# Optimization experiments

Hardware: AMD Instinct MI355X
Metric: run time of the kernel (lower is better)

Reference implementation:

```python
"""Hybrid streaming-encoder trunk: 4 interleaved layers alternating between a
multi-scale causal pooling mixer (PoolFormer style, layers 0 and 2) and a chunked
spatial-gating MLP mixer (gMLP style, layers 1 and 3). Every layer is followed by
a 4-head cross-attention into 256 memory tokens and a squared-ReLU channel MLP.
Pre-RMSNorm before every sub-layer, plain residual adds, one final RMSNorm.

Inputs:  x   (BATCH, SEQ, D_MODEL) float32
         mem (BATCH, N_MEM, D_MODEL) float32
         plus per-layer parameters (see setup_inputs)
Output:  (BATCH, SEQ, D_MODEL)
"""
import jax, jax.numpy as jnp
from jax import lax

D_MODEL = 1024
BATCH = 16
SEQ = 4096
DEPTH = 4

CHUNK = 64
N_MIXERS = 2
POOL_WINDOWS = (2, 4, 8, 16)
N_POOL_GROUPS = len(POOL_WINDOWS)
POOL_GROUP_DIM = D_MODEL // N_POOL_GROUPS
SGU_BLOCK = 128
SGU_GROUPS = 4
SGU_DIM = D_MODEL
SGU_GROUP_DIM = SGU_DIM // SGU_GROUPS
N_MEM = 256
MEM_HEADS = 4
MEM_HEAD_DIM = D_MODEL // MEM_HEADS
D_FF = 4 * D_MODEL
EPS = 1e-6
N_A_LAYERS = (DEPTH + 1) // 2
N_B_LAYERS = DEPTH // 2


def rmsnorm(x, g):
    xf = x.astype(jnp.float32)
    y = xf * lax.rsqrt(jnp.mean(xf * xf, axis=-1, keepdims=True) + EPS)
    return (y * g.astype(jnp.float32)).astype(x.dtype)


def layernorm(x, g, b):
    xf = x.astype(jnp.float32)
    mu = jnp.mean(xf, axis=-1, keepdims=True)
    var = jnp.mean(jnp.square(xf - mu), axis=-1, keepdims=True)
    y = (xf - mu) * lax.rsqrt(var + EPS)
    return (y * g.astype(jnp.float32) + b.astype(jnp.float32)).astype(x.dtype)


def pool_mixer(h, w_grp, scale):
    """Multi-scale trailing-mean pooling minus identity, per-group linear map,
    per-channel scale. h: (B,S,D); w_grp: (G,Dg,Dg); scale: (D,)."""
    B, S, D = h.shape
    hf = h.astype(jnp.float32)
    cs = jnp.pad(jnp.cumsum(hf, axis=1), ((0, 0), (1, 0), (0, 0)))
    csg = cs.reshape(B, S + 1, N_POOL_GROUPS, POOL_GROUP_DIM)
    hg = hf.reshape(B, S, N_POOL_GROUPS, POOL_GROUP_DIM)
    t = jnp.arange(S)
    outs = []
    for g, w in enumerate(POOL_WINDOWS):
        c = csg[:, :, g]
        lo = jnp.maximum(t + 1 - w, 0)
        count = jnp.minimum(t + 1, w).astype(jnp.float32)
        mean = (c[:, t + 1] - c[:, lo]) / count[None, :, None]
        outs.append(mean - hg[:, :, g])
    pooled = jnp.stack(outs, axis=2)
    mixed = jnp.einsum('bsgc,gcd->bsgd', pooled, w_grp.astype(jnp.float32)).reshape(B, S, D)
    return (mixed * scale.astype(jnp.float32)).astype(h.dtype)


def sgu_mask():
    """Chunk-causal mask inside a 128-position block: p may read q iff
    chunk(q) <= chunk(p) (diagonal included)."""
    p = jnp.arange(SGU_BLOCK)
    return (p[:, None] // CHUNK) >= (p[None, :] // CHUNK)


def sgu_mixer(h, w_in, ln_g, ln_b, w_s, b_s, w_out):
    """gMLP spatial gating: z = gelu(h W_in) = [u, v]; v = LN(v);
    s = W_s v + b (per head group, within 128-position blocks); out = (u*s) W_out.
    w_in: (D,2*SGU_DIM); w_s: (G,128,128); b_s: (G,128); w_out: (SGU_DIM,D)."""
    B, S, D = h.shape
    z = jax.nn.gelu(h @ w_in)
    u, v = jnp.split(z, 2, axis=-1)
    v = layernorm(v, ln_g, ln_b)
    nblk = S // SGU_BLOCK
    v = v.reshape(B, nblk, SGU_BLOCK, SGU_GROUPS, SGU_GROUP_DIM)
    ws = jnp.where(sgu_mask()[None], w_s, jnp.zeros_like(w_s))
    s = jnp.einsum('gpq,bnqgc->bnpgc', ws, v) + b_s.T[None, None, :, :, None]
    s = s.reshape(B, S, SGU_DIM)
    return (u * s) @ w_out


def mem_attention(h, m, w_q, w_kv, w_o):
    """4-head cross-attention from frames into memory tokens.
    h: (B,S,D); m: (B,N_MEM,D)."""
    B, S, D = h.shape
    q = (h @ w_q).reshape(B, S, MEM_HEADS, MEM_HEAD_DIM)
    k, v = jnp.split(m @ w_kv, 2, axis=-1)
    k = k.reshape(B, N_MEM, MEM_HEADS, MEM_HEAD_DIM)
    v = v.reshape(B, N_MEM, MEM_HEADS, MEM_HEAD_DIM)
    scores = jnp.einsum('bshd,bnhd->bhsn', q, k).astype(jnp.float32) * (MEM_HEAD_DIM ** -0.5)
    p = jax.nn.softmax(scores, axis=-1).astype(v.dtype)
    o = jnp.einsum('bhsn,bnhd->bshd', p, v).reshape(B, S, D)
    return o @ w_o


def squared_relu_mlp(h, w1, w2):
    return jnp.square(jax.nn.relu(h @ w1)) @ w2


def setup_inputs(seed: int = 0) -> dict:
    key = jax.random.key(seed)
    ks = jax.random.split(key, 24)
    f32 = jnp.float32

    def nrm(k, shape, scale):
        return jax.random.normal(k, shape, f32) * scale

    def gain(k, shape):
        return 1.0 + 0.05 * jax.random.normal(k, shape, f32)

    out_scale = 0.5
    return {
        "x": jax.random.normal(ks[0], (BATCH, SEQ, D_MODEL), f32),
        "mem": jax.random.normal(ks[1], (BATCH, N_MEM, D_MODEL), f32),
        "norm_mix_g": gain(ks[2], (DEPTH, D_MODEL)),
        "norm_mem_g": gain(ks[3], (DEPTH, D_MODEL)),
        "norm_memkv_g": gain(ks[4], (DEPTH, D_MODEL)),
        "norm_ffn_g": gain(ks[5], (DEPTH, D_MODEL)),
        "final_norm_g": gain(ks[6], (D_MODEL,)),
        "pool_w": nrm(ks[7], (N_A_LAYERS, N_POOL_GROUPS, POOL_GROUP_DIM, POOL_GROUP_DIM), POOL_GROUP_DIM ** -0.5),
        "pool_scale": 0.5 + 0.05 * jax.random.normal(ks[8], (N_A_LAYERS, D_MODEL), f32),
        "sgu_w_in": nrm(ks[9], (N_B_LAYERS, D_MODEL, 2 * SGU_DIM), D_MODEL ** -0.5),
        "sgu_ln_g": gain(ks[10], (N_B_LAYERS, SGU_DIM)),
        "sgu_ln_b": nrm(ks[11], (N_B_LAYERS, SGU_DIM), 0.02),
        "sgu_w_s": nrm(ks[12], (N_B_LAYERS, SGU_GROUPS, SGU_BLOCK, SGU_BLOCK), 0.5 * SGU_BLOCK ** -0.5),
        "sgu_b_s": gain(ks[13], (N_B_LAYERS, SGU_GROUPS, SGU_BLOCK)),
        "sgu_w_out": nrm(ks[14], (N_B_LAYERS, SGU_DIM, D_MODEL), out_scale * SGU_DIM ** -0.5),
        "mem_w_q": nrm(ks[15], (DEPTH, D_MODEL, D_MODEL), D_MODEL ** -0.5),
        "mem_w_kv": nrm(ks[16], (DEPTH, D_MODEL, 2 * D_MODEL), D_MODEL ** -0.5),
        "mem_w_o": nrm(ks[17], (DEPTH, D_MODEL, D_MODEL), out_scale * D_MODEL ** -0.5),
        "ffn_w1": nrm(ks[18], (DEPTH, D_MODEL, D_FF), D_MODEL ** -0.5),
        "ffn_w2": nrm(ks[19], (DEPTH, D_FF, D_MODEL), out_scale * D_FF ** -0.5),
    }


def reference(x, mem, norm_mix_g, norm_mem_g, norm_memkv_g, norm_ffn_g, final_norm_g,
              pool_w, pool_scale, sgu_w_in, sgu_ln_g, sgu_ln_b, sgu_w_s, sgu_b_s, sgu_w_out,
              mem_w_q, mem_w_kv, mem_w_o, ffn_w1, ffn_w2):
    for i in range(DEPTH):
        h = rmsnorm(x, norm_mix_g[i])
        j = i // N_MIXERS
        if i % N_MIXERS == 0:
            x = x + pool_mixer(h, pool_w[j], pool_scale[j])
        else:
            x = x + sgu_mixer(h, sgu_w_in[j], sgu_ln_g[j], sgu_ln_b[j],
                              sgu_w_s[j], sgu_b_s[j], sgu_w_out[j])
        h = rmsnorm(x, norm_mem_g[i])
        m = rmsnorm(mem, norm_memkv_g[i])
        x = x + mem_attention(h, m, mem_w_q[i], mem_w_kv[i], mem_w_o[i])
        h = rmsnorm(x, norm_ffn_g[i])
        x = x + squared_relu_mlp(h, ffn_w1[i], ffn_w2[i])
    return rmsnorm(x, final_norm_g)
```

## Files before the change

kernel.hip:

```cpp
#include <hip/hip_runtime.h>
#include <hip/hip_cooperative_groups.h>
#include <cstdio>
#include <cstdint>
namespace cg = cooperative_groups;

#ifndef MK_SINGLE
#define MK_SINGLE 1
#endif

#define LAS __attribute__((address_space(3)))
typedef unsigned short bf16_t;
typedef short bf16x8 __attribute__((ext_vector_type(8)));
typedef float f32x4 __attribute__((ext_vector_type(4)));
typedef float f32x2 __attribute__((ext_vector_type(2)));
typedef float f32x16 __attribute__((ext_vector_type(16)));
typedef unsigned u32x4 __attribute__((ext_vector_type(4)));
typedef unsigned u32x2 __attribute__((ext_vector_type(2)));

constexpr int D = 1024, BATCH = 16, SEQ = 4096, DEPTH = 4, FF = 4096, NMEM = 256;
constexpr int M = BATCH * SEQ;
constexpr int MR = BATCH * NMEM;
constexpr float EPS = 1e-6f;
constexpr float QSCALE = 0.0625f * 1.4426950408889634f;

constexpr size_t MiB = 1u << 20;
constexpr size_t WS_H = 0, WS_T1 = 0, WS_O = 128 * MiB, WS_Z = 256 * MiB;
constexpr size_t WS_XB = 512 * MiB;
constexpr size_t WS_KALL = 640 * MiB, WS_VTALL = 672 * MiB, WS_MEMB = 704 * MiB;
constexpr size_t WS_SSQ0 = 712 * MiB, WS_SSQ1 = 716 * MiB, WS_VSTAT = 720 * MiB, WS_RSTDMEM = 728 * MiB;
constexpr size_t WS_CTL = 730 * MiB, CTL_BYTES = 16384;
constexpr size_t WS_WQ = 736 * MiB, WS_WO = 744 * MiB, WS_W1 = 752 * MiB, WS_W2 = 784 * MiB, WS_WK = 816 * MiB, WS_WV = 824 * MiB;
constexpr size_t WS_WIN = 832 * MiB, WS_WOUT = 840 * MiB, WS_PW = 844 * MiB, WS_END = 845 * MiB;

constexpr int LDS_BYTES = 147456;

struct Params {
    const float* in[20];
    float* out;
    unsigned char* ws;
    int ph_lo, ph_hi;
};

__device__ __forceinline__ unsigned cvt_pk_bf16(float lo, float hi) { unsigned r; asm volatile("v_cvt_pk_bf16_f32 %0, %1, %2" : "=v"(r) : "v"(lo), "v"(hi)); return r; }
__device__ __forceinline__ float wave_sum(float v) {
#pragma unroll
    for (int o = 1; o < 64; o <<= 1) v += __shfl_xor(v, o);
    return v;
}
__device__ __forceinline__ float gelu_tanh(float x) {
    const float y = 0.7978845608028654f * (x + 0.044715f * x * x * x);
    const float e = __builtin_amdgcn_exp2f(-2.0f * 1.4426950408889634f * y);
    return x * __builtin_amdgcn_rcpf(1.0f + e);
}

namespace pg8 {
constexpr int BM = 256, BK = 64, HALF = 128, HTB = HALF * BK * 2, STAGE_BYTES = 8 * HTB, NXCD = 8, WGM = 8;
__host__ __device__ __forceinline__ int lds_byte(int r, int c) { const int st = (r >> 4) * 2 + (c >> 5), rr = r & 15, cc = c & 31, ob = rr * 64 + cc * 2; return st * 1024 + (ob ^ (((ob >> 9) & 1) << 5)); }
__host__ __device__ __forceinline__ void stage_rc(int b, int& R, int& C) { const int st = b / 1024, sb = b % 1024, swz = sb ^ (((sb >> 9) & 1) << 5); R = (st >> 1) * 16 + swz / 64; C = (st & 1) * 32 + (swz % 64) / 2; }
__host__ __device__ __forceinline__ int perm32(int rho) { const int n = rho >> 4, i = rho & 15; return 8 * (i >> 2) + 4 * n + (i & 3); }

struct Unit { int pm, pn; };
struct Gemm { const bf16_t* A; const bf16_t* Bt; int M, N, K, lda, ldb, acol; };

struct StaticOrder {
    int nM, nN, nwg, G, c;
    __device__ void init(int M_, int N_, int G_, int c_) { nM = M_ / BM; nN = N_ / BM; nwg = nM * nN; G = G_; c = c_; }
    __device__ bool next(int i, Unit& u) const {
        const long L = (long)i * G + c; if (L >= nwg) return false;
        int wgid = (int)L; { const int q = nwg / NXCD, r = nwg % NXCD, xcd = wgid % NXCD, off = wgid / NXCD; wgid = (xcd < r ? xcd * (q + 1) : r * (q + 1) + (xcd - r) * q) + off; }
        const int nig = WGM * nN, gid = wgid / nig, fm = gid * WGM, gsz = (nM - fm) < WGM ? (nM - fm) : WGM;
        u.pm = fm + ((wgid % nig) % gsz); u.pn = (wgid % nig) / gsz; return true;
    }
};

__device__ __forceinline__ float rstd_from_slots(const float* ssq, int row, int fq) {
    const f32x4 v = *(const f32x4*)(ssq + (size_t)row * 16 + fq * 4);
    float s = (v[0] + v[1]) + (v[2] + v[3]);
    s += __shfl_xor(s, 16); s += __shfl_xor(s, 32);
    return __builtin_amdgcn_rsqf(s * (1.0f / 1024.0f) + EPS);
}

template <int MODE> struct EpiAct {
    bf16_t* O; int ldc; const float* ssq; float scale; const float* rvec; float* vstat;
    __device__ __forceinline__ void operator()(const f32x4 (&acc)[2][2][4][2], const Unit& u, int wr, int wc, int fr, int fq) const {
        const int row0 = u.pm * BM + wr * 64 + fr, col0 = u.pn * BM + wc * 32 + 8 * fq;
        f32x4 cs[2][2];
        if (MODE == 3) {
#pragma unroll
            for (int bj = 0; bj < 2; ++bj) { cs[bj][0] = *(const f32x4*)(rvec + col0 + bj * HALF); cs[bj][1] = *(const f32x4*)(rvec + col0 + bj * HALF + 4); }
        }
#pragma unroll
        for (int ai = 0; ai < 2; ++ai)
#pragma unroll
            for (int m = 0; m < 4; ++m) {
                const int row = row0 + ai * HALF + m * 16;
                float rs = 1.f;
                if (MODE == 0 || MODE == 1 || MODE == 2) rs = rstd_from_slots(ssq, row, fq);
                if (MODE == 0) rs *= scale;
                if (MODE == 4) rs = rvec[row];
                bf16_t* rowp = O + (size_t)row * ldc + col0;
                float s1 = 0.f, s2 = 0.f;
#pragma unroll
                for (int bj = 0; bj < 2; ++bj) {
                    f32x4 v0 = acc[ai][bj][m][0] * rs, v1 = acc[ai][bj][m][1] * rs;
                    if (MODE == 3) { v0 = acc[ai][bj][m][0] * cs[bj][0]; v1 = acc[ai][bj][m][1] * cs[bj][1]; }
                    if (MODE == 1) {
#pragma unroll
                        for (int j = 0; j < 4; ++j) { const float a = v0[j] > 0.f ? v0[j] : 0.f, b = v1[j] > 0.f ? v1[j] : 0.f; v0[j] = a * a; v1[j] = b * b; }
                    }
                    if (MODE == 2) {
#pragma unroll
                        for (int j = 0; j < 4; ++j) { v0[j] = gelu_tanh(v0[j]); v1[j] = gelu_tanh(v1[j]); }
#pragma unroll
                        for (int j = 0; j < 4; ++j) { s1 += v0[j] + v1[j]; s2 += v0[j] * v0[j] + v1[j] * v1[j]; }
                    }
                    u32x4 w; w.x = cvt_pk_bf16(v0[0], v0[1]); w.y = cvt_pk_bf16(v0[2], v0[3]); w.z = cvt_pk_bf16(v1[0], v1[1]); w.w = cvt_pk_bf16(v1[2], v1[3]);
                    *(u32x4*)(rowp + bj * HALF) = w;
                }
                if (MODE == 2) {
                    s1 += __shfl_xor(s1, 16); s1 += __shfl_xor(s1, 32); s2 += __shfl_xor(s2, 16); s2 += __shfl_xor(s2, 32);
                    if (u.pn >= 4 && fq == 0) { vstat[(size_t)row * 32 + (u.pn - 4) * 4 + wc] = s1; vstat[(size_t)row * 32 + 16 + (u.pn - 4) * 4 + wc] = s2; }
                }
            }
    }
};
template <bool F32IN> struct EpiResid {
    const float* xin; bf16_t* xb; float* ssq;
    __device__ __forceinline__ void operator()(const f32x4 (&acc)[2][2][4][2], const Unit& u, int wr, int wc, int fr, int fq) const {
        const int row0 = u.pm * BM + wr * 64 + fr, col0 = u.pn * BM + wc * 32 + 8 * fq;
#pragma unroll
        for (int ai = 0; ai < 2; ++ai)
#pragma unroll
            for (int m = 0; m < 4; ++m) {
                const int row = row0 + ai * HALF + m * 16; const size_t off = (size_t)row * D + col0;
                float ss = 0.f;
#pragma unroll
                for (int bj = 0; bj < 2; ++bj) {
                    f32x4 a0, a1;
                    if (F32IN) { a0 = *(const f32x4*)(xin + off + bj * HALF); a1 = *(const f32x4*)(xin + off + bj * HALF + 4); }
                    else { const u32x4 r = *(const u32x4*)(xb + off + bj * HALF);
                        a0 = (f32x4){__uint_as_float(r.x << 16), __uint_as_float(r.x & 0xffff0000u), __uint_as_float(r.y << 16), __uint_as_float(r.y & 0xffff0000u)};
                        a1 = (f32x4){__uint_as_float(r.z << 16), __uint_as_float(r.z & 0xffff0000u), __uint_as_float(r.w << 16), __uint_as_float(r.w & 0xffff0000u)}; }
                    const f32x4 v0 = a0 + acc[ai][bj][m][0], v1 = a1 + acc[ai][bj][m][1];
                    u32x4 w; w.x = cvt_pk_bf16(v0[0], v0[1]); w.y = cvt_pk_bf16(v0[2], v0[3]); w.z = cvt_pk_bf16(v1[0], v1[1]); w.w = cvt_pk_bf16(v1[2], v1[3]);
                    *(u32x4*)(xb + off + bj * HALF) = w;
                    const unsigned ww[4] = {w.x, w.y, w.z, w.w};
#pragma unroll
                    for (int j = 0; j < 4; ++j) { const float lo = __uint_as_float(ww[j] << 16), hi = __uint_as_float(ww[j] & 0xffff0000u); ss += lo * lo + hi * hi; }
                }
                ss += __shfl_xor(ss, 16); ss += __shfl_xor(ss, 32);
                if (fq == 0) ssq[(size_t)row * 16 + u.pn * 4 + wc] = ss;
                asm volatile("" ::: "memory");
            }
    }
};

template <class Epi>
__device__ __forceinline__ void gemm_phase(LAS unsigned char* lds, const Gemm g, const StaticOrder& S, const Epi& E) {
    int tid_ = threadIdx.x; asm volatile("" : "+v"(tid_));
    const int tid = tid_, wid = __builtin_amdgcn_readfirstlane(tid >> 6), lane = tid & 63, wr = wid >> 2, wc = wid & 3, fr = lane & 15, fq = lane >> 4;
    const int nt = g.K / BK;
    unsigned voffA[2], voffB[2];
#pragma unroll
    for (int i = 0; i < 2; ++i) { int R, C; stage_rc(tid * 16 + i * 8192, R, C); const int Rb = (R & ~31) + perm32(R & 31);
        voffA[i] = (unsigned)(R * g.lda + C) * 2u; voffB[i] = (unsigned)(Rb * g.ldb + C) * 2u; }
    const size_t kstep = (size_t)(BK * 2);
    const size_t hstepA = (size_t)HALF * g.lda * 2, hstepB = (size_t)HALF * g.ldb * 2;
    const size_t tstepA = 2 * hstepA, tstepB = 2 * hstepB, cstepA = (size_t)g.acol * 2;
    const unsigned ldsw = (unsigned)wid * 1024u;
    const int aoff = lds_byte(wr * 64 + fr, fq * 8), boff = lds_byte(wc * 32 + fr, fq * 8);
#define PG8_SA(b, h) (((b) * 2 + (h)) * HTB)
#define PG8_SB(b, h) ((4 + (b) * 2 + (h)) * HTB)
#define PG8_STAGE(bufoff, gbase, voff) do { _Pragma("unroll") for (int _i = 0; _i < 2; ++_i) \
        __builtin_amdgcn_global_load_lds((const unsigned*)((const char*)(gbase) + (voff)[_i]), (LAS unsigned*)(lds + (bufoff) + ldsw + _i * 8192), 16, 0, 0); } while (0)
#define PG8_LDA(dst, b, h) do { _Pragma("unroll") for (int m = 0; m < 4; ++m) _Pragma("unroll") for (int k = 0; k < 2; ++k) dst[m][k] = *(const LAS bf16x8*)(lds + PG8_SA(b, h) + aoff + m * 2048 + k * 1024); } while (0)
#define PG8_LDB(dst, b, h) do { _Pragma("unroll") for (int n = 0; n < 2; ++n) _Pragma("unroll") for (int k = 0; k < 2; ++k) dst[n][k] = *(const LAS bf16x8*)(lds + PG8_SB(b, h) + boff + n * 2048 + k * 1024); } while (0)
#define PG8_MMA(ai, bj, At, Bt) do { __builtin_amdgcn_s_setprio(1); _Pragma("unroll") for (int m = 0; m < 4; ++m) _Pragma("unroll") for (int n = 0; n < 2; ++n) _Pragma("unroll") for (int k = 0; k < 2; ++k) \
        acc[ai][bj][m][n] = __builtin_amdgcn_mfma_f32_16x16x32_bf16(Bt[n][k], At[m][k], acc[ai][bj][m][n], 0, 0, 0); __builtin_amdgcn_s_setprio(0); } while (0)
#define PG8_WAIT_V(n) asm volatile("s_waitcnt vmcnt(" #n ")" ::: "memory")
#define PG8_WAIT_L(n) asm volatile("s_waitcnt lgkmcnt(" #n ")" ::: "memory")
#define PG8_BAR __builtin_amdgcn_s_barrier()
#define PG8_SCHED __builtin_amdgcn_sched_barrier(0)
    Unit cur, nxt; int ui = 0;
    if (!S.next(0, cur)) return;
    f32x4 acc[2][2][4][2];
#pragma unroll
    for (int a = 0; a < 2; ++a)
#pragma unroll
        for (int b = 0; b < 2; ++b)
#pragma unroll
            for (int m = 0; m < 4; ++m)
#pragma unroll
                for (int n = 0; n < 2; ++n) acc[a][b][m][n] = (f32x4){0.f, 0.f, 0.f, 0.f};
    bf16x8 At[4][2], B0[2][2], B1[2][2];
    const char* cA = (const char*)g.A + (size_t)cur.pm * tstepA + (size_t)cur.pn * cstepA; const char* cB = (const char*)g.Bt + (size_t)cur.pn * tstepB;
    PG8_STAGE(PG8_SB(0, 0), cB, voffB); PG8_STAGE(PG8_SB(0, 1), cB + hstepB, voffB); PG8_STAGE(PG8_SA(0, 0), cA, voffA); PG8_STAGE(PG8_SA(0, 1), cA + hstepA, voffA);
    if (wr == 1) PG8_BAR;
    PG8_WAIT_V(2); PG8_BAR;
    PG8_STAGE(PG8_SB(1, 0), cB + kstep, voffB); PG8_STAGE(PG8_SA(1, 0), cA + kstep, voffA); PG8_STAGE(PG8_SB(1, 1), cB + hstepB + kstep, voffB);
    PG8_WAIT_V(6); PG8_BAR;
    for (;;) {
        const bool has_next = S.next(ui + 1, nxt);
        const char* nA = has_next ? (const char*)g.A + (size_t)nxt.pm * tstepA + (size_t)nxt.pn * cstepA : cA; const char* nB = has_next ? (const char*)g.Bt + (size_t)nxt.pn * tstepB : cB;
        for (int t = 0; t < nt; t += 2) {
            const bool last = (t == nt - 2);
            const char* a1 = cA + (size_t)(t + 1) * kstep;
            const char* a2 = last ? nA : cA + (size_t)(t + 2) * kstep; const char* b2 = last ? nB : cB + (size_t)(t + 2) * kstep;
            const char* a3 = a2 + kstep; const char* b3 = b2 + kstep;
            PG8_LDB(B0, 0, 0); PG8_LDB(B1, 0, 1); PG8_SCHED; PG8_LDA(At, 0, 0); PG8_STAGE(PG8_SA(1, 1), a1 + hstepA, voffA);
            PG8_WAIT_V(8); PG8_WAIT_L(0); PG8_BAR; PG8_MMA(0, 0, At, B0); PG8_MMA(0, 1, At, B1); PG8_BAR; PG8_SCHED;
            PG8_LDA(At, 0, 1); PG8_STAGE(PG8_SB(0, 0), b2, voffB); PG8_STAGE(PG8_SB(0, 1), b2 + hstepB, voffB); PG8_STAGE(PG8_SA(0, 0), a2, voffA);
            PG8_WAIT_V(8); PG8_WAIT_L(0); PG8_BAR; PG8_MMA(1, 0, At, B0); PG8_MMA(1, 1, At, B1); PG8_BAR; PG8_SCHED;
            PG8_LDB(B0, 1, 0); PG8_LDB(B1, 1, 1); PG8_SCHED; PG8_LDA(At, 1, 0); PG8_STAGE(PG8_SA(0, 1), a2 + hstepA, voffA);
            PG8_WAIT_V(8); PG8_WAIT_L(0); PG8_BAR; PG8_MMA(0, 0, At, B0); PG8_MMA(0, 1, At, B1); PG8_BAR; PG8_SCHED;
            PG8_LDA(At, 1, 1); PG8_STAGE(PG8_SB(1, 0), b3, voffB); PG8_STAGE(PG8_SB(1, 1), b3 + hstepB, voffB); PG8_STAGE(PG8_SA(1, 0), a3, voffA);
            PG8_WAIT_V(8); PG8_WAIT_L(0); PG8_BAR; PG8_MMA(1, 0, At, B0); PG8_MMA(1, 1, At, B1); PG8_BAR; PG8_SCHED;
        }
        if (wr == 0) PG8_BAR;
        E(acc, cur, wr, wc, fr, fq);
        if (!has_next) break;
#pragma unroll
        for (int a = 0; a < 2; ++a)
#pragma unroll
            for (int b = 0; b < 2; ++b)
#pragma unroll
                for (int m = 0; m < 4; ++m)
#pragma unroll
                    for (int n = 0; n < 2; ++n) acc[a][b][m][n] = (f32x4){0.f, 0.f, 0.f, 0.f};
// ... 154 lines not shown
    constexpr int APITCH = 272;
    LAS unsigned char* Aimg = lds;
    LAS unsigned char* VT = lds + 34816;
    LAS float* mu = (LAS float*)(lds + 34816 + 65536); LAS float* rsd = mu + 128;
    int tid_ = threadIdx.x; asm volatile("" : "+v"(tid_));
    const int tid = tid_, lane = tid & 63, wave = __builtin_amdgcn_readfirstlane(tid >> 6);
    const int g = blockIdx.x & 3;
    bool first = true;
    for (int u = blockIdx.x; u < (M / 128) * 4; u += G) {
        const int nb = u >> 2; const size_t rowb = (size_t)nb * 128;
        __syncthreads();
        if (tid < 128) {
            const f32x4* p = (const f32x4*)(vstat + (rowb + tid) * 32); float s1 = 0.f, s2 = 0.f;
#pragma unroll
            for (int i = 0; i < 4; ++i) { const f32x4 a = p[i], b = p[4 + i]; s1 += (a[0] + a[1]) + (a[2] + a[3]); s2 += (b[0] + b[1]) + (b[2] + b[3]); }
            const float m = s1 * (1.0f / D), var = s2 * (1.0f / D) - m * m;
            mu[tid] = m; rsd[tid] = 1.0f / sqrtf(fmaxf(var, 0.f) + EPS);
        }
        if (first) {
            first = false;
            const float* wg = wsf + (size_t)g * 128 * 128;
#pragma unroll
            for (int i = 0; i < 8; ++i) { const int e = (tid + 512 * i) * 4, p = e >> 7, q = e & 127; f32x4 v = *(const f32x4*)(wg + e);
                if ((p >> 6) < (q >> 6)) v = (f32x4){0.f, 0.f, 0.f, 0.f};
                u32x2 w; w.x = cvt_pk_bf16(v[0], v[1]); w.y = cvt_pk_bf16(v[2], v[3]); *(LAS u32x2*)(Aimg + p * APITCH + q * 2) = w; }
        }
        __syncthreads();
        {
            const int cp = tid & 31, c0 = 8 * cp; float gg[8], bb[8];
#pragma unroll
            for (int e = 0; e < 8; ++e) { gg[e] = lng[g * 256 + c0 + e]; bb[e] = lnb[g * 256 + c0 + e]; }
#pragma unroll 2
            for (int i = 0; i < 8; ++i) {
                const int q = (tid >> 5) + 16 * i;
                const u32x4 raw = *(const u32x4*)(Z + (rowb + q) * 2048 + 1024 + g * 256 + c0);
                const float m = mu[q], r = rsd[q];
                const unsigned wv[4] = {raw.x, raw.y, raw.z, raw.w};
#pragma unroll
                for (int e = 0; e < 8; ++e) {
                    const float v = __uint_as_float((e & 1) ? (wv[e >> 1] & 0xffff0000u) : (wv[e >> 1] << 16));
                    const float y = (v - m) * r * gg[e] + bb[e];
                    const unsigned pk = cvt_pk_bf16(y, y);
                    const int c = c0 + e, chunk = (q >> 3) ^ ((c >> 3) & 15) ^ (c & 7);
                    *(LAS unsigned short*)(VT + c * 256 + chunk * 16 + (q & 7) * 2) = (unsigned short)pk;
                }
            }
        }
        __syncthreads();
        f32x4 acc[2][8];
#pragma unroll
        for (int ct = 0; ct < 2; ++ct)
#pragma unroll
            for (int pt = 0; pt < 8; ++pt) acc[ct][pt] = (f32x4){0.f, 0.f, 0.f, 0.f};
        const int l16 = lane & 15, l4 = lane >> 4;
#pragma unroll
        for (int ks = 0; ks < 4; ++ks) {
            bf16x8 af[2], bfr[8];
#pragma unroll
            for (int ct = 0; ct < 2; ++ct) { const int c = wave * 32 + ct * 16 + l16, chunk = (4 * ks + l4) ^ ((c >> 3) & 15) ^ (c & 7); af[ct] = *(const LAS bf16x8*)(VT + c * 256 + chunk * 16); }
#pragma unroll
            for (int pt = 0; pt < 8; ++pt) bfr[pt] = *(const LAS bf16x8*)(Aimg + (pt * 16 + l16) * APITCH + (32 * ks + 8 * l4) * 2);
#pragma unroll
            for (int ct = 0; ct < 2; ++ct)
#pragma unroll
                for (int pt = 0; pt < 8; ++pt) acc[ct][pt] = __builtin_amdgcn_mfma_f32_16x16x32_bf16(af[ct], bfr[pt], acc[ct][pt], 0, 0, 0);
        }
#pragma unroll
        for (int pt = 0; pt < 8; ++pt) {
            const int p = pt * 16 + l16; const float bsv = bsf[g * 128 + p];
#pragma unroll
            for (int ct = 0; ct < 2; ++ct) {
                const int c = g * 256 + wave * 32 + ct * 16 + 4 * l4;
                const u32x2 uu = *(const u32x2*)(Z + (rowb + p) * 2048 + c);
                const float u0 = __uint_as_float(uu.x << 16), u1 = __uint_as_float(uu.x & 0xffff0000u), u2 = __uint_as_float(uu.y << 16), u3 = __uint_as_float(uu.y & 0xffff0000u);
                const f32x4 s = acc[ct][pt] + bsv;
                u32x2 w; w.x = cvt_pk_bf16(u0 * s[0], u1 * s[1]); w.y = cvt_pk_bf16(u2 * s[2], u3 * s[3]);
                *(u32x2*)(T1 + (rowb + p) * D + c) = w;
            }
        }
    }
}

constexpr int ATT_BUF = 36864;
__device__ __forceinline__ int sig23(int r) { return (r & ~12) | ((r & 4) << 1) | ((r & 8) >> 1); }

__device__ __forceinline__ void attn_issue(int st, int first_unit, int L, const bf16_t* Q, const bf16_t* Kall, const bf16_t* Vtall, u32x4 (&pre)[4], bf16x8 (&qpre)[4], int tid) {
    const int unit = first_unit + (st >> 3), chn = st & 7, pm = unit >> 2, h = unit & 3, b = pm >> 4;
    const int lane = tid & 63, wave = tid >> 6;
    if (chn < 4) {
#pragma unroll
        for (int i = 0; i < 4; ++i) { const int p = tid + 512 * i, rho = p >> 3, part = p & 7;
            pre[i] = *(const u32x4*)(Kall + (size_t)(b * 256 + sig23(rho)) * 4096 + L * 1024 + h * 256 + chn * 64 + part * 8); }
        const bf16_t* qp = Q + (size_t)(pm * 256 + wave * 32 + (lane & 31)) * D + h * 256 + chn * 64 + (lane >> 5) * 8;
#pragma unroll
        for (int ks = 0; ks < 4; ++ks) qpre[ks] = *(const bf16x8*)(qp + ks * 16);
    } else {
        const int vc = chn - 4;
#pragma unroll
        for (int i = 0; i < 4; ++i) { const int p = tid + 512 * i, r = p >> 5, part = p & 31;
            pre[i] = *(const u32x4*)(Vtall + (size_t)(L * 1024 + h * 256 + vc * 64 + r) * 4096 + b * 256 + part * 8); }
    }
}
__device__ __forceinline__ void attn_commit(int st, LAS unsigned char* lds, const u32x4 (&pre)[4], int tid) {
    LAS unsigned char* buf = lds + (st & 1) * ATT_BUF; const int chn = st & 7;
    if (chn < 4) {
#pragma unroll
        for (int i = 0; i < 4; ++i) { const int p = tid + 512 * i, rho = p >> 3, part = p & 7; *(LAS u32x4*)(buf + rho * 144 + part * 16) = pre[i]; }
    } else {
#pragma unroll
        for (int i = 0; i < 4; ++i) { const int p = tid + 512 * i, r = p >> 5, part = p & 31; *(LAS u32x4*)(buf + r * 528 + part * 16) = pre[i]; }
    }
}

__device__ __forceinline__ void attn_phase(LAS unsigned char* lds, const bf16_t* Q, const bf16_t* Kall, const bf16_t* Vtall, bf16_t* O, int L, int G) {
    int tid_ = threadIdx.x; asm volatile("" : "+v"(tid_));
    const int tid = tid_, lane = tid & 63, wave = __builtin_amdgcn_readfirstlane(tid >> 6), l32 = lane & 31, half = lane >> 5;
    const int bx = blockIdx.x, vcu = (G % 8 == 0) ? (bx % 8) * (G / 8) + bx / 8 : bx;
    const int nper = (1024 + G - 1) / G, first_unit = vcu * nper;
    int nunits = 1024 - first_unit; if (nunits > nper) nunits = nper; if (nunits <= 0) return;
    const int nsteps = nunits * 8;
    u32x4 pre[4]; bf16x8 qpre[4], qcur[4];
    __syncthreads();
    attn_issue(0, first_unit, L, Q, Kall, Vtall, pre, qpre, tid);
    attn_commit(0, lds, pre, tid);
#pragma unroll
    for (int ks = 0; ks < 4; ++ks) qcur[ks] = qpre[ks];
    __syncthreads();
    int st = 0;
    for (int ui = 0; ui < nunits; ++ui) {
        const int unit = first_unit + ui, pm = unit >> 2, h = unit & 3;
        f32x16 S[8];
#pragma unroll
        for (int mt = 0; mt < 8; ++mt)
#pragma unroll
            for (int i = 0; i < 16; ++i) S[mt][i] = 0.f;
        for (int kc = 0; kc < 4; ++kc, ++st) {
            if (st + 1 < nsteps) attn_issue(st + 1, first_unit, L, Q, Kall, Vtall, pre, qpre, tid);
            const LAS unsigned char* buf = lds + (st & 1) * ATT_BUF;
#pragma unroll
            for (int ks = 0; ks < 4; ++ks)
#pragma unroll
                for (int mt = 0; mt < 8; ++mt) {
                    const bf16x8 kf = *(const LAS bf16x8*)(buf + (32 * mt + l32) * 144 + ks * 32 + half * 16);
                    S[mt] = __builtin_amdgcn_mfma_f32_32x32x16_bf16(kf, qcur[ks], S[mt], 0, 0, 0);
                }
            if (st + 1 < nsteps) attn_commit(st + 1, lds, pre, tid);
#pragma unroll
            for (int ks = 0; ks < 4; ++ks) qcur[ks] = qpre[ks];
            __syncthreads();
        }
        float mx = -3.0e38f;
#pragma unroll
        for (int mt = 0; mt < 8; ++mt)
#pragma unroll
            for (int i = 0; i < 16; ++i) mx = fmaxf(mx, S[mt][i]);
        mx = fmaxf(mx, __shfl_xor(mx, 32));
        float lsum = 0.f;
        bf16x8 pf[8][2];
#pragma unroll
        for (int mt = 0; mt < 8; ++mt) {
#pragma unroll
            for (int i = 0; i < 16; ++i) { const float p = __builtin_amdgcn_exp2f(S[mt][i] - mx); S[mt][i] = p; lsum += p; }
#pragma unroll
            for (int s2 = 0; s2 < 2; ++s2) { u32x4 w; w.x = cvt_pk_bf16(S[mt][8 * s2 + 0], S[mt][8 * s2 + 1]); w.y = cvt_pk_bf16(S[mt][8 * s2 + 2], S[mt][8 * s2 + 3]);
                w.z = cvt_pk_bf16(S[mt][8 * s2 + 4], S[mt][8 * s2 + 5]); w.w = cvt_pk_bf16(S[mt][8 * s2 + 6], S[mt][8 * s2 + 7]); pf[mt][s2] = __builtin_bit_cast(bf16x8, w); }
        }
        lsum += __shfl_xor(lsum, 32);
        const float inv = 1.0f / lsum;
        bf16_t* orow = O + (size_t)(pm * 256 + wave * 32 + l32) * D + h * 256;
        for (int vc = 0; vc < 4; ++vc, ++st) {
            if (st + 1 < nsteps) attn_issue(st + 1, first_unit, L, Q, Kall, Vtall, pre, qpre, tid);
            const LAS unsigned char* buf = lds + (st & 1) * ATT_BUF;
            f32x16 o[2];
#pragma unroll
            for (int ht = 0; ht < 2; ++ht)
#pragma unroll
                for (int i = 0; i < 16; ++i) o[ht][i] = 0.f;
#pragma unroll
            for (int mt = 0; mt < 8; ++mt)
#pragma unroll
                for (int s2 = 0; s2 < 2; ++s2)
#pragma unroll
                    for (int ht = 0; ht < 2; ++ht) {
                        const bf16x8 vf = *(const LAS bf16x8*)(buf + (32 * ht + l32) * 528 + (32 * mt + 16 * s2 + 8 * half) * 2);
                        o[ht] = __builtin_amdgcn_mfma_f32_32x32x16_bf16(vf, pf[mt][s2], o[ht], 0, 0, 0);
                    }
#pragma unroll
            for (int ht = 0; ht < 2; ++ht)
#pragma unroll
                for (int i4 = 0; i4 < 4; ++i4) {
                    u32x2 w; w.x = cvt_pk_bf16(o[ht][4 * i4 + 0] * inv, o[ht][4 * i4 + 1] * inv); w.y = cvt_pk_bf16(o[ht][4 * i4 + 2] * inv, o[ht][4 * i4 + 3] * inv);
                    *(u32x2*)(orow + vc * 64 + ht * 32 + i4 * 8 + half * 4) = w;
                }
            if (st + 1 < nsteps) attn_commit(st + 1, lds, pre, tid);
#pragma unroll
            for (int ks = 0; ks < 4; ++ks) qcur[ks] = qpre[ks];
            __syncthreads();
        }
    }
}

__device__ __forceinline__ void final_norm_phase(const bf16_t* xb, float* out, const float* gain, int G) {
    int tid_ = threadIdx.x; asm volatile("" : "+v"(tid_));
    const int tid = tid_, lane = tid & 63, wave = tid >> 6, gw = blockIdx.x * 8 + wave, NGW = G * 8;
    f32x4 gv[4];
#pragma unroll
    for (int j = 0; j < 2; ++j) { gv[2 * j] = *(const f32x4*)(gain + 512 * j + 8 * lane); gv[2 * j + 1] = *(const f32x4*)(gain + 512 * j + 8 * lane + 4); }
    for (int r = gw; r < M; r += NGW) {
        f32x4 v[4]; float s = 0.f;
#pragma unroll
        for (int j = 0; j < 2; ++j) { const u32x4 q = *(const u32x4*)(xb + (size_t)r * D + 512 * j + 8 * lane);
            v[2 * j] = (f32x4){__uint_as_float(q.x << 16), __uint_as_float(q.x & 0xffff0000u), __uint_as_float(q.y << 16), __uint_as_float(q.y & 0xffff0000u)};
            v[2 * j + 1] = (f32x4){__uint_as_float(q.z << 16), __uint_as_float(q.z & 0xffff0000u), __uint_as_float(q.w << 16), __uint_as_float(q.w & 0xffff0000u)}; }
#pragma unroll
        for (int j = 0; j < 4; ++j) s += (v[j][0] * v[j][0] + v[j][1] * v[j][1]) + (v[j][2] * v[j][2] + v[j][3] * v[j][3]);
        s = wave_sum(s);
        const float rs = 1.0f / sqrtf(s * (1.0f / D) + EPS);
#pragma unroll
        for (int j = 0; j < 2; ++j) { *(f32x4*)(out + (size_t)r * D + 512 * j + 8 * lane) = v[2 * j] * rs * gv[2 * j]; *(f32x4*)(out + (size_t)r * D + 512 * j + 8 * lane + 4) = v[2 * j + 1] * rs * gv[2 * j + 1]; }
    }
}

#define XB_TMO      128
#define XB_XCNT(j)  (256  + 64 * (j))
#define XB_XSUB(j)  (1280 + 64 * (j))
#define XB_XGEN(j)  (2304 + 64 * (j))
#define XB_TOP      3328
#define XB_TOPGEN   3392
#define XCD_BAR_WORDS 3456
#define XB_SPIN_CAP (1u << 20)
__device__ __forceinline__ unsigned xb_ld(unsigned* p)              { return __hip_atomic_load(p, __ATOMIC_RELAXED, __HIP_MEMORY_SCOPE_AGENT); }
__device__ __forceinline__ unsigned xb_add(unsigned* p, unsigned v) { return __hip_atomic_fetch_add(p, v, __ATOMIC_RELAXED, __HIP_MEMORY_SCOPE_AGENT); }
__device__ __forceinline__ unsigned xb_xcc_id() { return (unsigned)__builtin_amdgcn_s_getreg((3 << 11) | 20) & 0xFu; }
#define XB_SPIN(cond, bar) do { unsigned _sp = 0; while (cond) { __builtin_amdgcn_s_sleep(1); \
    if ((++_sp & 255u) == 0u) { if (xb_ld(&(bar)[XB_TMO])) break; if (_sp > XB_SPIN_CAP) { atomicAdd(&(bar)[XB_TMO], 1u); break; } } } } while (0)
struct XcdBarrier { unsigned* bar; unsigned x; volatile LAS unsigned* st; };
__device__ __forceinline__ XcdBarrier xcd_barrier_post(unsigned* bar, volatile LAS unsigned* st) {
    XcdBarrier b; b.bar = bar; b.x = xb_xcc_id(); b.st = st;
    if (threadIdx.x == 0) (void)xb_add(&bar[XB_XCNT(b.x)], 1u);
    return b;
}
__device__ __forceinline__ void xcd_barrier_complete(unsigned* bar, unsigned x, unsigned& nloc, unsigned& nx) {
    const unsigned G = gridDim.x * gridDim.y * gridDim.z;
    unsigned sum, cnt, mine, sp = 0u;
    for (;;) {
        sum = 0u; cnt = 0u; mine = 0u;
#pragma unroll
        for (unsigned j = 0; j < 16; ++j) { const unsigned c = xb_ld(&bar[XB_XCNT(j)]); sum += c; cnt += (c > 0u) ? 1u : 0u; mine = (j == x) ? c : mine; }
        if (sum == G) break;
        __builtin_amdgcn_s_sleep(1);
        if ((++sp & 255u) == 0u) { if (xb_ld(&bar[XB_TMO])) break; if (sp > XB_SPIN_CAP) { atomicAdd(&bar[XB_TMO], 1u); break; } }
    }
    nloc = mine > 0u ? mine : 1u; nx = cnt > 0u ? cnt : 1u;
}
__device__ __forceinline__ void xcd_barrier(const XcdBarrier& b) {
    asm volatile("s_waitcnt vmcnt(0)" ::: "memory");
    __syncthreads();
    if (threadIdx.x == 0) {
        unsigned* bar = b.bar;
        __builtin_amdgcn_s_waitcnt(0);
        unsigned nloc = b.st[0], nx = b.st[1];
        if (nloc == 0u) { xcd_barrier_complete(bar, b.x, nloc, nx); b.st[0] = nloc; b.st[1] = nx; }
        const unsigned old = xb_add(&bar[XB_XSUB(b.x)], 1u);
        const unsigned gen = old / nloc;
        if (old + 1u == (gen + 1u) * nloc) {
            __builtin_amdgcn_fence(__ATOMIC_RELEASE, "agent");
            asm volatile("s_waitcnt vmcnt(0)" ::: "memory");
            const unsigned og = xb_add(&bar[XB_TOP], 1u);
            const unsigned tg = og / nx;
            if (og + 1u == (tg + 1u) * nx) xb_add(&bar[XB_TOPGEN], 1u);
            else XB_SPIN(xb_ld(&bar[XB_TOPGEN]) == tg, bar);
            __builtin_amdgcn_fence(__ATOMIC_ACQUIRE, "agent");
            xb_add(&bar[XB_XGEN(b.x)], 1u);
            asm volatile("s_waitcnt vmcnt(0)" ::: "memory");
        } else {
            XB_SPIN(xb_ld(&bar[XB_XGEN(b.x)]) == gen, bar);
            __builtin_amdgcn_fence(__ATOMIC_ACQUIRE, "agent");
            asm volatile("s_waitcnt vmcnt(0)" ::: "memory");
        }
    }
// ... 97 lines not shown
```

Baseline: 8.078 ms.

## Store K/V in attention-tiled layout and stage Q/O through LDS

The KV projection epilogues (modes 3 and 4) now write K and V^T straight into a per-(layer,batch,head) chunked layout, so each attention step loads one contiguous 16K-element block instead of strided gathers. Q tiles are loaded row-coalesced and staged through a per-wave LDS area. Attention output is written back through the same LDS staging so global stores are full 16-byte rows. Epilogue stores become nontemporal, and the MFMA loops are split into load batches and MFMA batches with sched barriers. The cost is extra LDS space and traffic plus hand-placed waitcnt and barrier code, and the scatter addressing must match the new reader indexing exactly.

```diff
diff --git a/kernel.hip b/kernel.hip
--- a/kernel.hip
+++ b/kernel.hip
@@ -53,6 +53,7 @@
     return x * __builtin_amdgcn_rcpf(1.0f + e);
 }
 
+__device__ __forceinline__ int sig23(int r) { return (r & ~12) | ((r & 4) << 1) | ((r & 8) >> 1); }
 namespace pg8 {
 constexpr int BM = 256, BK = 64, HALF = 128, HTB = HALF * BK * 2, STAGE_BYTES = 8 * HTB, NXCD = 8, WGM = 8;
 __host__ __device__ __forceinline__ int lds_byte(int r, int c) { const int st = (r >> 4) * 2 + (c >> 5), rr = r & 15, cc = c & 31, ob = rr * 64 + cc * 2; return st * 1024 + (ob ^ (((ob >> 9) & 1) << 5)); }
@@ -99,6 +100,8 @@
                 if (MODE == 0) rs *= scale;
                 if (MODE == 4) rs = rvec[row];
                 bf16_t* rowp = O + (size_t)row * ldc + col0;
+                if (MODE == 4) { const int b = row >> 8, n = row & 255; rowp = O + ((size_t)(b * 4) << 16) + (sig23(n) << 6); }
+                if (MODE == 3) { const int Lh = row >> 8, d = row & 255; rowp = O + ((size_t)((Lh >> 2) * 64 + (Lh & 3)) << 16) + ((d >> 6) << 14) + ((d & 63) << 8); }
                 float s1 = 0.f, s2 = 0.f;
 #pragma unroll
                 for (int bj = 0; bj < 2; ++bj) {
@@ -115,7 +118,10 @@
                         for (int j = 0; j < 4; ++j) { s1 += v0[j] + v1[j]; s2 += v0[j] * v0[j] + v1[j] * v1[j]; }
                     }
                     u32x4 w; w.x = cvt_pk_bf16(v0[0], v0[1]); w.y = cvt_pk_bf16(v0[2], v0[3]); w.z = cvt_pk_bf16(v1[0], v1[1]); w.w = cvt_pk_bf16(v1[2], v1[3]);
-                    *(u32x4*)(rowp + bj * HALF) = w;
+                    bf16_t* sp = rowp + bj * HALF;
+                    if (MODE == 4) { const int col = col0 + bj * HALF, L = col >> 10, h = (col >> 8) & 3, d = col & 255; sp = rowp + ((size_t)(L * 64 + h) << 16) + ((d >> 6) << 14) + (d & 63); }
+                    if (MODE == 3) { const int col = col0 + bj * HALF, b = col >> 8, n = col & 255; sp = rowp + ((size_t)(b * 4) << 16) + n; }
+                    __builtin_nontemporal_store(w, (u32x4*)sp);
                 }
                 if (MODE == 2) {
                     s1 += __shfl_xor(s1, 16); s1 += __shfl_xor(s1, 32); s2 += __shfl_xor(s2, 16); s2 += __shfl_xor(s2, 32);
@@ -143,7 +149,7 @@
                         a1 = (f32x4){__uint_as_float(r.z << 16), __uint_as_float(r.z & 0xffff0000u), __uint_as_float(r.w << 16), __uint_as_float(r.w & 0xffff0000u)}; }
                     const f32x4 v0 = a0 + acc[ai][bj][m][0], v1 = a1 + acc[ai][bj][m][1];
                     u32x4 w; w.x = cvt_pk_bf16(v0[0], v0[1]); w.y = cvt_pk_bf16(v0[2], v0[3]); w.z = cvt_pk_bf16(v1[0], v1[1]); w.w = cvt_pk_bf16(v1[2], v1[3]);
-                    *(u32x4*)(xb + off + bj * HALF) = w;
+                    __builtin_nontemporal_store(w, (u32x4*)(xb + off + bj * HALF));
                     const unsigned ww[4] = {w.x, w.y, w.z, w.w};
 #pragma unroll
                     for (int j = 0; j < 4; ++j) { const float lo = __uint_as_float(ww[j] << 16), hi = __uint_as_float(ww[j] & 0xffff0000u); ss += lo * lo + hi * hi; }
@@ -464,30 +470,29 @@
 }
 
 constexpr int ATT_BUF = 36864;
-__device__ __forceinline__ int sig23(int r) { return (r & ~12) | ((r & 4) << 1) | ((r & 8) >> 1); }
-
-__device__ __forceinline__ void attn_issue(int st, int first_unit, int L, const bf16_t* Q, const bf16_t* Kall, const bf16_t* Vtall, u32x4 (&pre)[4], bf16x8 (&qpre)[4], int tid) {
+constexpr int ATT_STG = 2 * ATT_BUF, ATT_STG_W = 32 * 144;
+
+__device__ __forceinline__ void attn_issue(int st, int first_unit, int L, const bf16_t* Q, const bf16_t* Kall, const bf16_t* Vtall, u32x4 (&pre)[4], u32x4 (&qpre)[4], int tid) {
     const int unit = first_unit + (st >> 3), chn = st & 7, pm = unit >> 2, h = unit & 3, b = pm >> 4;
     const int lane = tid & 63, wave = tid >> 6;
+    const bf16_t* src = ((chn < 4) ? Kall : Vtall) + ((size_t)((L * 16 + b) * 4 + h) << 16) + (chn & 3) * 16384;
+#pragma unroll
+    for (int i = 0; i < 4; ++i) pre[i] = *(const u32x4*)(src + (size_t)(tid + 512 * i) * 8);
     if (chn < 4) {
-#pragma unroll
-        for (int i = 0; i < 4; ++i) { const int p = tid + 512 * i, rho = p >> 3, part = p & 7;
-            pre[i] = *(const u32x4*)(Kall + (size_t)(b * 256 + sig23(rho)) * 4096 + L * 1024 + h * 256 + chn * 64 + part * 8); }
-        const bf16_t* qp = Q + (size_t)(pm * 256 + wave * 32 + (lane & 31)) * D + h * 256 + chn * 64 + (lane >> 5) * 8;
-#pragma unroll
-        for (int ks = 0; ks < 4; ++ks) qpre[ks] = *(const bf16x8*)(qp + ks * 16);
-    } else {
-        const int vc = chn - 4;
-#pragma unroll
-        for (int i = 0; i < 4; ++i) { const int p = tid + 512 * i, r = p >> 5, part = p & 31;
-            pre[i] = *(const u32x4*)(Vtall + (size_t)(L * 1024 + h * 256 + vc * 64 + r) * 4096 + b * 256 + part * 8); }
-    }
-}
-__device__ __forceinline__ void attn_commit(int st, LAS unsigned char* lds, const u32x4 (&pre)[4], int tid) {
+        const bf16_t* qp = Q + (size_t)(pm * 256 + wave * 32 + (lane >> 3)) * D + h * 256 + chn * 64 + (lane & 7) * 8;
+#pragma unroll
+        for (int j = 0; j < 4; ++j) qpre[j] = *(const u32x4*)(qp + (size_t)(8 * j) * D);
+    }
+}
+__device__ __forceinline__ void attn_commit(int st, LAS unsigned char* lds, const u32x4 (&pre)[4], const u32x4 (&qpre)[4], int tid) {
     LAS unsigned char* buf = lds + (st & 1) * ATT_BUF; const int chn = st & 7;
+    const int lane = tid & 63, wave = tid >> 6;
     if (chn < 4) {
 #pragma unroll
         for (int i = 0; i < 4; ++i) { const int p = tid + 512 * i, rho = p >> 3, part = p & 7; *(LAS u32x4*)(buf + rho * 144 + part * 16) = pre[i]; }
+        LAS unsigned char* stg = lds + ATT_STG + wave * ATT_STG_W;
+#pragma unroll
+        for (int j = 0; j < 4; ++j) *(LAS u32x4*)(stg + ((lane >> 3) + 8 * j) * 144 + (lane & 7) * 16) = qpre[j];
     } else {
 #pragma unroll
         for (int i = 0; i < 4; ++i) { const int p = tid + 512 * i, r = p >> 5, part = p & 31; *(LAS u32x4*)(buf + r * 528 + part * 16) = pre[i]; }
@@ -501,12 +506,11 @@
     const int nper = (1024 + G - 1) / G, first_unit = vcu * nper;
     int nunits = 1024 - first_unit; if (nunits > nper) nunits = nper; if (nunits <= 0) return;
     const int nsteps = nunits * 8;
-    u32x4 pre[4]; bf16x8 qpre[4], qcur[4];
+    LAS unsigned char* stg = lds + ATT_STG + wave * ATT_STG_W;
+    u32x4 pre[4], qpre[4];
     __syncthreads();
     attn_issue(0, first_unit, L, Q, Kall, Vtall, pre, qpre, tid);
-    attn_commit(0, lds, pre, tid);
-#pragma unroll
-    for (int ks = 0; ks < 4; ++ks) qcur[ks] = qpre[ks];
+    attn_commit(0, lds, pre, qpre, tid);
     __syncthreads();
     int st = 0;
     for (int ui = 0; ui < nunits; ++ui) {
@@ -520,16 +524,22 @@
             if (st + 1 < nsteps) attn_issue(st + 1, first_unit, L, Q, Kall, Vtall, pre, qpre, tid);
             const LAS unsigned char* buf = lds + (st & 1) * ATT_BUF;
 #pragma unroll
-            for (int ks = 0; ks < 4; ++ks)
-#pragma unroll
-                for (int mt = 0; mt < 8; ++mt) {
-                    const bf16x8 kf = *(const LAS bf16x8*)(buf + (32 * mt + l32) * 144 + ks * 32 + half * 16);
-                    S[mt] = __builtin_amdgcn_mfma_f32_32x32x16_bf16(kf, qcur[ks], S[mt], 0, 0, 0);
+            for (int ks = 0; ks < 4; ++ks) {
+                const bf16x8 qk = *(const LAS bf16x8*)(stg + l32 * 144 + ks * 32 + half * 16);
+#pragma unroll
+                for (int mh = 0; mh < 2; ++mh) {
+                    bf16x8 kf[4];
+#pragma unroll
+                    for (int mt = 0; mt < 4; ++mt) kf[mt] = *(const LAS bf16x8*)(buf + (32 * (4 * mh + mt) + l32) * 144 + ks * 32 + half * 16);
+                    __builtin_amdgcn_sched_barrier(0);
+#pragma unroll
+                    for (int mt = 0; mt < 4; ++mt) S[4 * mh + mt] = __builtin_amdgcn_mfma_f32_32x32x16_bf16(kf[mt], qk, S[4 * mh + mt], 0, 0, 0);
+                    __builtin_amdgcn_sched_barrier(0);
                 }
-            if (st + 1 < nsteps) attn_commit(st + 1, lds, pre, tid);
-#pragma unroll
-            for (int ks = 0; ks < 4; ++ks) qcur[ks] = qpre[ks];
-            __syncthreads();
+            }
+            asm volatile("" ::: "memory");
+            if (st + 1 < nsteps) attn_commit(st + 1, lds, pre, qpre, tid);
+            asm volatile("s_waitcnt lgkmcnt(0)" ::: "memory"); __builtin_amdgcn_s_barrier(); asm volatile("" ::: "memory");
         }
         float mx = -3.0e38f;
 #pragma unroll
@@ -549,7 +559,7 @@
         }
         lsum += __shfl_xor(lsum, 32);
         const float inv = 1.0f / lsum;
-        bf16_t* orow = O + (size_t)(pm * 256 + wave * 32 + l32) * D + h * 256;
+        bf16_t* obase = O + (size_t)(pm * 256 + wave * 32 + (lane >> 3)) * D + h * 256 + (lane & 7) * 8;
         for (int vc = 0; vc < 4; ++vc, ++st) {
             if (st + 1 < nsteps) attn_issue(st + 1, first_unit, L, Q, Kall, Vtall, pre, qpre, tid);
             const LAS unsigned char* buf = lds + (st & 1) * ATT_BUF;
@@ -559,25 +569,40 @@
 #pragma unroll
                 for (int i = 0; i < 16; ++i) o[ht][i] = 0.f;
 #pragma unroll
-            for (int mt = 0; mt < 8; ++mt)
-#pragma unroll
-                for (int s2 = 0; s2 < 2; ++s2)
-#pragma unroll
-                    for (int ht = 0; ht < 2; ++ht) {
-                        const bf16x8 vf = *(const LAS bf16x8*)(buf + (32 * ht + l32) * 528 + (32 * mt + 16 * s2 + 8 * half) * 2);
-                        o[ht] = __builtin_amdgcn_mfma_f32_32x32x16_bf16(vf, pf[mt][s2], o[ht], 0, 0, 0);
-                    }
+            for (int mp = 0; mp < 4; ++mp) {
+                bf16x8 vf[2][2][2];
+#pragma unroll
+                for (int mi = 0; mi < 2; ++mi)
+#pragma unroll
+                    for (int s2 = 0; s2 < 2; ++s2)
+#pragma unroll
+                        for (int ht = 0; ht < 2; ++ht) vf[mi][s2][ht] = *(const LAS bf16x8*)(buf + (32 * ht + l32) * 528 + (32 * (2 * mp + mi) + 16 * s2 + 8 * half) * 2);
+                __builtin_amdgcn_sched_barrier(0);
+#pragma unroll
+                for (int mi = 0; mi < 2; ++mi)
+#pragma unroll
+                    for (int s2 = 0; s2 < 2; ++s2)
+#pragma unroll
+                        for (int ht = 0; ht < 2; ++ht) o[ht] = __builtin_amdgcn_mfma_f32_32x32x16_bf16(vf[mi][s2][ht], pf[2 * mp + mi][s2], o[ht], 0, 0, 0);
+                __builtin_amdgcn_sched_barrier(0);
+            }
+            asm volatile("" ::: "memory");
 #pragma unroll
             for (int ht = 0; ht < 2; ++ht)
 #pragma unroll
                 for (int i4 = 0; i4 < 4; ++i4) {
                     u32x2 w; w.x = cvt_pk_bf16(o[ht][4 * i4 + 0] * inv, o[ht][4 * i4 + 1] * inv); w.y = cvt_pk_bf16(o[ht][4 * i4 + 2] * inv, o[ht][4 * i4 + 3] * inv);
-                    *(u32x2*)(orow + vc * 64 + ht * 32 + i4 * 8 + half * 4) = w;
+                    *(LAS u32x2*)(stg + l32 * 144 + (ht * 32 + i4 * 8 + half * 4) * 2) = w;
                 }
-            if (st + 1 < nsteps) attn_commit(st + 1, lds, pre, tid);
-#pragma unroll
-            for (int ks = 0; ks < 4; ++ks) qcur[ks] = qpre[ks];
-            __syncthreads();
+            asm volatile("s_waitcnt lgkmcnt(0)" ::: "memory");
+#pragma unroll
+            for (int j = 0; j < 4; ++j) {
+                const u32x4 v = *(const LAS u32x4*)(stg + ((lane >> 3) + 8 * j) * 144 + (lane & 7) * 16);
+                __builtin_nontemporal_store(v, (u32x4*)(obase + (size_t)(8 * j) * D + vc * 64));
+            }
+            asm volatile("" ::: "memory");
+            if (st + 1 < nsteps) attn_commit(st + 1, lds, pre, qpre, tid);
+            asm volatile("s_waitcnt lgkmcnt(0)" ::: "memory"); __builtin_amdgcn_s_barrier(); asm volatile("" ::: "memory");
         }
     }
 }
```

Result: faster. 7.874 ms (-2.5%).
